# Kernel tuning notes

Measured on AMD Instinct MI355X. Metric: run time of the kernel, lower is better.

## Reference

```python
"""Hybrid decoder trunk: DEPTH layers, each with four parallel causal token mixers plus a squared-ReLU MLP.

Each layer: h = RMSNorm(x); one combined projection of h gives q/k/v for four mixers
(stick-breaking attention, dilated sliding-window attention, forgetting attention,
differential attention), FoX forget logits and per-branch gate logits. Every branch output
(256 wide) is projected to D_MODEL, the branches are merged by per-channel sigmoid gates, and
one output projection is added to the residual. Then x += W_down relu(W_up RMSNorm(x))^2.
A final RMSNorm is applied. Input x: (BATCH, SEQ, D_MODEL) float32. Output: same shape.
"""
import math
import jax, jax.numpy as jnp
from jax import lax
import numpy as np

D_MODEL = 1024
BATCH = 8
SEQ = 2048
DEPTH = 2

HEAD_DIM = 64
BLOCK_Q = 128
N_SB_HEADS = 4
DIL_PATTERNS = ((128, 1), (512, 4), (2048, 16))
N_DIL_GROUPS = len(DIL_PATTERNS)
N_DIL_HEADS = 4
N_FOX_HEADS = 4
N_DIFF_HEADS = 4
DIFF_QK_DIM = HEAD_DIM // 2
N_BRANCH = 4
BRANCH_WIDTH = 4 * HEAD_DIM
D_FF = 4 * D_MODEL
RMS_EPS = 1e-6
N_ALIBI = N_DIL_GROUPS * N_DIL_HEADS + N_DIFF_HEADS

SB_W = N_SB_HEADS * HEAD_DIM
DIL_W = N_DIL_GROUPS * N_DIL_HEADS * HEAD_DIM
FOX_W = N_FOX_HEADS * HEAD_DIM
DIFF_QK_W = N_DIFF_HEADS * 2 * DIFF_QK_DIM
DIFF_V_W = N_DIFF_HEADS * HEAD_DIM
GATE_W = N_BRANCH * D_MODEL
SPLIT_SIZES = (SB_W,) * 3 + (DIL_W,) * 3 + (FOX_W,) * 3 + (N_FOX_HEADS,) + (DIFF_QK_W, DIFF_QK_W, DIFF_V_W) + (GATE_W,)
D_IN = sum(SPLIT_SIZES)
SPLIT_OFFSETS = tuple(sum(SPLIT_SIZES[:i + 1]) for i in range(len(SPLIT_SIZES) - 1))


def rms_norm(x, g):
    xf = x.astype(jnp.float32)
    y = xf * lax.rsqrt(jnp.mean(xf * xf, axis=-1, keepdims=True) + RMS_EPS)
    return (y * g.astype(jnp.float32)).astype(x.dtype)


def alibi_slopes():
    return jnp.asarray(2.0 ** (-8.0 * np.arange(1, N_ALIBI + 1) / N_ALIBI), dtype=jnp.float32)


def _stick_breaking(q_blk, k, v, dist):
    z = jnp.einsum('bqhd,bshd->bhqs', q_blk, k).astype(jnp.float32) * (HEAD_DIM ** -0.5)
    strict = dist > 0
    log_keep = jnp.where(strict, jax.nn.log_sigmoid(-z), 0.0)
    log_between = lax.cumsum(log_keep, axis=3, reverse=True) - log_keep
    a = jnp.where(strict, jnp.exp(jax.nn.log_sigmoid(z) + log_between), 0.0)
    return jnp.einsum('bhqs,bshd->bqhd', a.astype(v.dtype), v)


def _dilated(q_blk, k, v, t_idx, slopes):
    outs, lses = [], []
    for g, (window, dil) in enumerate(DIL_PATTERNS):
        dists = dil * jnp.arange(window // dil + 1)
        idx = t_idx[:, None] - dists[None, :]
        valid = idx >= 0
        idx = jnp.maximum(idx, 0)
        kg = jnp.take(k[:, :, g], idx, axis=1)
        vg = jnp.take(v[:, :, g], idx, axis=1)
        s = jnp.einsum('bqhd,bqnhd->bhqn', q_blk[:, :, g], kg).astype(jnp.float32) * (HEAD_DIM ** -0.5)
        s = s - slopes[g][:, None, None] * dists.astype(jnp.float32)
        s = jnp.where(valid, s, -jnp.inf)
        lse = jax.nn.logsumexp(s, axis=-1)
        p = jnp.exp(s - lse[..., None])
        outs.append(jnp.einsum('bhqn,bqnhd->bqhd', p.astype(v.dtype), vg))
        lses.append(lse)
    alpha = jax.nn.softmax(jnp.stack(lses, axis=0), axis=0)
    alpha = jnp.transpose(alpha, (0, 1, 3, 2))[..., None]
    return jnp.sum(alpha.astype(v.dtype) * jnp.stack(outs, axis=0), axis=0)


def _forgetting(q_blk, k, v, cum_blk, cum, dist):
    s = jnp.einsum('bqhd,bshd->bhqs', q_blk, k).astype(jnp.float32) * (HEAD_DIM ** -0.5)
    s = s + jnp.transpose(cum_blk, (0, 2, 1))[..., None] - jnp.transpose(cum, (0, 2, 1))[:, :, None, :]
    p = jax.nn.softmax(jnp.where(dist >= 0, s, -jnp.inf), axis=-1)
    return jnp.einsum('bhqs,bshd->bqhd', p.astype(v.dtype), v)


def _differential(q_blk, k, v, dist, slopes, lam):
    s = jnp.einsum('bqhcd,bshcd->bchqs', q_blk, k).astype(jnp.float32) * (DIFF_QK_DIM ** -0.5)
    s = s - slopes[:, None, None] * dist.astype(jnp.float32)
    p = jax.nn.softmax(jnp.where(dist >= 0, s, -jnp.inf), axis=-1)
    w = p[:, 0] - lam * p[:, 1]
    return jnp.einsum('bhqs,bshd->bqhd', w.astype(v.dtype), v)


def _token_mixers(h, w_in, b_forget, lam, diff_g, diff_out_scale, slopes_dil, slopes_diff):
    bsz, seq, _ = h.shape
    proj = h @ w_in
    (qa, ka, va, qb, kb, vb, qc, kc, vc, f_logit, qd, kd, vd, gate_logit) = jnp.split(proj, SPLIT_OFFSETS, axis=-1)
    qa, ka, va = (a.reshape(bsz, seq, N_SB_HEADS, HEAD_DIM) for a in (qa, ka, va))
    qb, kb, vb = (a.reshape(bsz, seq, N_DIL_GROUPS, N_DIL_HEADS, HEAD_DIM) for a in (qb, kb, vb))
    qc, kc, vc = (a.reshape(bsz, seq, N_FOX_HEADS, HEAD_DIM) for a in (qc, kc, vc))
    qd, kd = (a.reshape(bsz, seq, N_DIFF_HEADS, 2, DIFF_QK_DIM) for a in (qd, kd))
    vd = vd.reshape(bsz, seq, N_DIFF_HEADS, HEAD_DIM)
    log_f = jax.nn.log_sigmoid(f_logit.astype(jnp.float32) + b_forget.astype(jnp.float32))
    cum = jnp.cumsum(log_f, axis=1)
    s_idx = jnp.arange(seq)

    def block(q0):
        t_idx = q0 + jnp.arange(BLOCK_Q)
        dist = t_idx[:, None] - s_idx[None, :]
        sl = lambda a: lax.dynamic_slice_in_dim(a, q0, BLOCK_Q, axis=1)
        return (_stick_breaking(sl(qa), ka, va, dist),
                _dilated(sl(qb), kb, vb, t_idx, slopes_dil),
                _forgetting(sl(qc), kc, vc, sl(cum), cum, dist),
                _differential(sl(qd), kd, vd, dist, slopes_diff, lam))

    o_a, o_b, o_c, o_d = lax.map(block, jnp.arange(seq // BLOCK_Q) * BLOCK_Q)
    unblock = lambda o: jnp.moveaxis(o, 0, 1).reshape(bsz, seq, o.shape[3], o.shape[4])
    o_d = rms_norm(unblock(o_d), diff_g) * diff_out_scale
    ys = jnp.stack([unblock(o_a), unblock(o_b), unblock(o_c), o_d], axis=2)
    return ys.reshape(bsz, seq, N_BRANCH, BRANCH_WIDTH), gate_logit


def setup_inputs(seed: int = 0) -> dict:
    key = jax.random.key(seed)
    ks = jax.random.split(key, 16)
    nrm = lambda k, shape, scale: jax.random.normal(k, shape, jnp.float32) * scale
    return {
        'x': nrm(ks[0], (BATCH, SEQ, D_MODEL), 1.0),
        'mix_norm_g': 1.0 + nrm(ks[1], (DEPTH, D_MODEL), 0.05),
        'w_in': nrm(ks[2], (DEPTH, D_MODEL, D_IN), D_MODEL ** -0.5),
        'b_forget': jax.random.uniform(ks[3], (DEPTH, N_FOX_HEADS), jnp.float32, 1.0, 4.0),
        'lambda_q1': nrm(ks[4], (DEPTH, DIFF_QK_DIM), 0.1),
        'lambda_k1': nrm(ks[5], (DEPTH, DIFF_QK_DIM), 0.1),
        'lambda_q2': nrm(ks[6], (DEPTH, DIFF_QK_DIM), 0.1),
        'lambda_k2': nrm(ks[7], (DEPTH, DIFF_QK_DIM), 0.1),
        'diff_norm_g': 1.0 + nrm(ks[8], (DEPTH, HEAD_DIM), 0.05),
        'w_branch': nrm(ks[9], (DEPTH, N_BRANCH, BRANCH_WIDTH, D_MODEL), BRANCH_WIDTH ** -0.5),
        'w_out': nrm(ks[10], (DEPTH, D_MODEL, D_MODEL), D_MODEL ** -0.5),
        'mlp_norm_g': 1.0 + nrm(ks[11], (DEPTH, D_MODEL), 0.05),
        'w_up': nrm(ks[12], (DEPTH, D_MODEL, D_FF), D_MODEL ** -0.5),
        'w_down': nrm(ks[13], (DEPTH, D_FF, D_MODEL), D_FF ** -0.5),
        'final_norm_g': 1.0 + nrm(ks[14], (D_MODEL,), 0.05),
    }


def reference(x, mix_norm_g, w_in, b_forget, lambda_q1, lambda_k1, lambda_q2, lambda_k2, diff_norm_g, w_branch, w_out, mlp_norm_g, w_up, w_down, final_norm_g):
    bsz, seq, _ = x.shape
    slopes = alibi_slopes()
    n0, n1 = N_DIL_HEADS, N_DIL_HEADS + N_DIFF_HEADS
    slopes_dil = jnp.stack([slopes[:n0], slopes[n1:n1 + N_DIL_HEADS], slopes[n1 + N_DIL_HEADS:]], axis=0)
    slopes_diff = slopes[n0:n1]
    for l in range(DEPTH):
        lambda_init = 0.8 - 0.6 * math.exp(-0.3 * l)
        lam = (jnp.exp(jnp.sum(lambda_q1[l].astype(jnp.float32) * lambda_k1[l].astype(jnp.float32)))
               - jnp.exp(jnp.sum(lambda_q2[l].astype(jnp.float32) * lambda_k2[l].astype(jnp.float32))) + lambda_init)
        h = rms_norm(x, mix_norm_g[l])
        ys, gate_logit = _token_mixers(h, w_in[l], b_forget[l], lam, diff_norm_g[l], 1.0 - lambda_init, slopes_dil, slopes_diff)
        branch = jnp.einsum('bsnc,ncd->bsnd', ys, w_branch[l])
        gates = jax.nn.sigmoid(gate_logit.reshape(bsz, seq, N_BRANCH, D_MODEL))
        x = x + jnp.sum(gates * branch, axis=2) @ w_out[l]
        h = rms_norm(x, mlp_norm_g[l])
        x = x + jnp.square(jax.nn.relu(h @ w_up[l])) @ w_down[l]
    return rms_norm(x, final_norm_g)
```

## Files before the change

### kernel.hip

```cpp
#include <hip/hip_runtime.h>
#include <hip/hip_cooperative_groups.h>
#include <cstdio>
#include <cstdint>
namespace cg = cooperative_groups;

#define LAS __attribute__((address_space(3)))
typedef unsigned short bf16_t;
typedef short bf16x8 __attribute__((ext_vector_type(8)));
typedef float f32x4 __attribute__((ext_vector_type(4)));
typedef float f32x16 __attribute__((ext_vector_type(16)));
typedef unsigned u32x4 __attribute__((ext_vector_type(4)));
typedef unsigned u32x2 __attribute__((ext_vector_type(2)));
typedef float f32x2_t __attribute__((ext_vector_type(2)));
typedef __bf16 bf16x2_t __attribute__((ext_vector_type(2)));

constexpr int DM = 1024, BATCH = 8, SEQ = 2048, DEPTH = 2, TOK = BATCH * SEQ, DFF = 4096, DIN = 8708;
constexpr int HT = TOK / 2;
constexpr int NPROJ = 35 * 256;
constexpr int LDQK = 12 * 256;
constexpr float LOG2E = 1.4426950408889634f, LN2 = 0.6931471805599453f;
constexpr float RMS_EPS = 1e-6f;

constexpr size_t MiB = 1u << 20;
constexpr size_t WS_CTL = 0, CTL_BYTES = 65536;
// ... 287 lines not shown
            for (int m = 0; m < 4; ++m) { const int row = row0 + ai * HALF + m * 16; const float s = rs[ai][m];
#pragma unroll
                for (int bj = 0; bj < 2; ++bj) { f32x4 v0 = acc[ai][bj][m][0] * s, v1 = acc[ai][bj][m][1] * s;
#pragma unroll
                    for (int i = 0; i < 4; ++i) { const float a = fmaxf(v0[i], 0.f), b = fmaxf(v1[i], 0.f); v0[i] = a * a; v1[i] = b * b; }
                    u32x4 w; w.x = cvtpk(v0[0], v0[1]); w.y = cvtpk(v0[2], v0[3]); w.z = cvtpk(v1[0], v1[1]); w.w = cvtpk(v1[2], v1[3]);
                    *(u32x4*)(H + (size_t)row * DFF + col0 + bj * HALF) = w; } }
    }
};
}

__device__ __forceinline__ int win_src(int n) {
    if (n < 3840) return n;
    if (n < 4608) return n + 4;
    if (n < 4864) return (n - 4608 < 4) ? 3840 + (n - 4608) : -1;
    return n - 4864 + 4612;
}
template <int CMAP>
__device__ __forceinline__ void transpose_item(const float* W, int K, int N, int Nsrc, const float* gain, bf16_t* WT, LAS float* scr, int item, int lane) {
    const int nblk = N / 32, kb = item / nblk, nb = item % nblk, k0 = 64 * kb, n0 = 32 * nb;
    const int n = n0 + (lane & 31); const int src = CMAP ? win_src(n) : n;
    const bool live = (src >= 0); const float* wp = W + (size_t)(k0 + (lane >> 5)) * Nsrc + (live ? src : 0); const float* gp = gain ? gain + k0 + (lane >> 5) : nullptr;
    float wv[32];
#pragma unroll
    for (int i = 0; i < 32; ++i) wv[i] = wp[(size_t)(2 * i) * Nsrc];
#pragma unroll
    for (int i = 0; i < 32; ++i) { float v = live ? wv[i] : 0.f; if (gp) v *= gp[2 * i]; scr[(2 * i + (lane >> 5)) * 33 + (lane & 31)] = v; }
    asm volatile("s_waitcnt lgkmcnt(0)" ::: "memory");
    const int c = lane & 7;
#pragma unroll
    for (int j = 0; j < 4; ++j) { const int nn = (lane >> 3) + 8 * j; const LAS float* s = scr + (8 * c) * 33 + nn;
        u32x4 o; o.x = cvtpk(s[0 * 33], s[1 * 33]); o.y = cvtpk(s[2 * 33], s[3 * 33]); o.z = cvtpk(s[4 * 33], s[5 * 33]); o.w = cvtpk(s[6 * 33], s[7 * 33]);
        *(u32x4*)(WT + (size_t)(n0 + nn) * K + k0 + 8 * c) = o; }
    asm volatile("s_waitcnt lgkmcnt(0)" ::: "memory");
}

__device__ __forceinline__ void branch_item(const float* Wn, int n, bf16_t* WBP, LAS float* scr, int item, int lane) {
    const int kb = item >> 5, nb = item & 31, k0 = 64 * kb, n0 = 32 * nb;
    const float* wp = Wn + (size_t)(k0 + (lane >> 5)) * DM + n0 + (lane & 31);
    float wv[32];
#pragma unroll
    for (int i = 0; i < 32; ++i) wv[i] = wp[(size_t)(2 * i) * DM];
#pragma unroll
    for (int i = 0; i < 32; ++i) scr[(2 * i + (lane >> 5)) * 33 + (lane & 31)] = wv[i];
    asm volatile("s_waitcnt lgkmcnt(0)" ::: "memory");
    const int c = lane & 7, bj = n & 1, pair = n >> 1;
    const u32x4 zero = {0u, 0u, 0u, 0u};
#pragma unroll
    for (int j = 0; j < 4; ++j) { const int nn = (lane >> 3) + 8 * j; const LAS float* sp = scr + (8 * c) * 33 + nn; const int d = n0 + nn;
        u32x4 o; o.x = cvtpk(sp[0 * 33], sp[1 * 33]); o.y = cvtpk(sp[2 * 33], sp[3 * 33]); o.z = cvtpk(sp[4 * 33], sp[5 * 33]); o.w = cvtpk(sp[6 * 33], sp[7 * 33]);
        bf16_t* row = WBP + ((size_t)((pair * 8 + (d >> 7)) * 256 + bj * 128 + (d & 127))) * 512 + k0 + 8 * c;
        *(u32x4*)(row + 256 * bj) = o; *(u32x4*)(row + 256 * (1 - bj)) = zero; }
    asm volatile("s_waitcnt lgkmcnt(0)" ::: "memory");
}

#define MFMA32(a, b, c) __builtin_amdgcn_mfma_f32_32x32x16_bf16((a), (b), (c), 0, 0, 0)
__device__ __forceinline__ bf16x8 ld16(const bf16_t* p) { return *(const bf16x8*)p; }
__device__ __forceinline__ bf16x8 pack8(const f32x16& s, int b) { u32x4 w; w.x = cvtpk(s[b], s[b + 1]); w.y = cvtpk(s[b + 2], s[b + 3]); w.z = cvtpk(s[b + 4], s[b + 5]); w.w = cvtpk(s[b + 6], s[b + 7]); return __builtin_bit_cast(bf16x8, w); }
__device__ __forceinline__ int crow(int r, int hi) { return (r & 3) + 8 * (r >> 2) + 4 * hi; }
__device__ __forceinline__ void store_o(bf16_t* orow, const f32x16& o0, const f32x16& o1, int hi) {
#pragma unroll
    for (int g = 0; g < 4; ++g) {
        u32x2 a; a.x = cvtpk(o0[4 * g], o0[4 * g + 1]); a.y = cvtpk(o0[4 * g + 2], o0[4 * g + 3]); *(u32x2*)(orow + 8 * g + 4 * hi) = a;
        u32x2 b; b.x = cvtpk(o1[4 * g], o1[4 * g + 1]); b.y = cvtpk(o1[4 * g + 2], o1[4 * g + 3]); *(u32x2*)(orow + 32 + 8 * g + 4 * hi) = b; }
}

struct KFrag { bf16x8 k[4]; };
struct VFrag { bf16x8 v[4]; };
__device__ __forceinline__ void k_load(KFrag& f, const bf16_t* Ks, int kb, int r32, int hi) {
    const bf16_t* kp = Ks + (size_t)(kb * 32 + r32) * LDQK + hi * 8;
#pragma unroll
    for (int ds = 0; ds < 4; ++ds) f.k[ds] = ld16(kp + ds * 16);
}
__device__ __forceinline__ void v_load(VFrag& f, const bf16_t* VTs, int kb, int r32, int hi) {
    const bf16_t* vp = VTs + (size_t)r32 * SEQ + kb * 32 + hi * 8;
    f.v[0] = ld16(vp); f.v[1] = ld16(vp + 16); f.v[2] = ld16(vp + 32 * SEQ); f.v[3] = ld16(vp + 32 * SEQ + 16);
}
__device__ __forceinline__ void q_load(bf16x8 (&qf)[4], const bf16_t* Qs, int qb, int r32, int hi) {
    const bf16_t* qp = Qs + (size_t)(qb * 32 + r32) * LDQK + hi * 8;
#pragma unroll
    for (int ds = 0; ds < 4; ++ds) qf[ds] = ld16(qp + ds * 16);
}

template <int MODE>
__device__ __forceinline__ void sm_unit(const bf16_t* Qs, const bf16_t* Ks, const bf16_t* VTs, int qb, int kb_hi, int kb_lo, float slope2, const LAS float* cl,
                                        f32x16& o0, f32x16& o1, float& m_out, float& l_out, int lane) {
    const int r32 = lane & 31, hi = lane >> 5;
    constexpr int NDS = (MODE == 2) ? 2 : 4;
    constexpr float SC2 = ((MODE == 2) ? 0.17677669529663687f : 0.125f) * LOG2E;
    bf16x8 qf[NDS];
    { const bf16_t* qp = Qs + (size_t)(qb * 32 + r32) * LDQK + hi * 8;
#pragma unroll
      for (int ds = 0; ds < NDS; ++ds) qf[ds] = ld16(qp + ds * 16); }
    bf16x8 nk[NDS];
    { const bf16_t* kp = Ks + (size_t)(kb_hi * 32 + r32) * LDQK + hi * 8;
#pragma unroll
      for (int ds = 0; ds < NDS; ++ds) nk[ds] = ld16(kp + ds * 16); }
    float m = -INFINITY, l = 0.f;
#pragma unroll
    for (int i = 0; i < 16; ++i) { o0[i] = 0.f; o1[i] = 0.f; }
    for (int kb = kb_hi; kb >= kb_lo; --kb) {
        bf16x8 ck[NDS];
#pragma unroll
        for (int ds = 0; ds < NDS; ++ds) ck[ds] = nk[ds];
        VFrag cv; v_load(cv, VTs, kb, r32, hi);
        if (kb > kb_lo) { const bf16_t* kp = Ks + (size_t)((kb - 1) * 32 + r32) * LDQK + hi * 8;
#pragma unroll
            for (int ds = 0; ds < NDS; ++ds) nk[ds] = ld16(kp + ds * 16); }
        f32x16 s;
#pragma unroll
        for (int i = 0; i < 16; ++i) s[i] = 0.f;
#pragma unroll
        for (int ds = 0; ds < NDS; ++ds) s = MFMA32(ck[ds], qf[ds], s);
        const int d0 = (qb - kb) * 32 + r32;
        if (MODE == 0) {
#pragma unroll
            for (int r = 0; r < 16; ++r) { const float v = s[r] * SC2 + cl[33 * kb + crow(r, hi)]; s[r] = (crow(r, hi) <= d0) ? v : -INFINITY; }
        } else if (MODE == 1) {
#pragma unroll
            for (int r = 0; r < 16; ++r) { const int dist = d0 - crow(r, hi); const float v = s[r] * SC2 - slope2 * (float)dist; s[r] = ((unsigned)dist <= 128u) ? v : -INFINITY; }
        } else {
#pragma unroll
            for (int r = 0; r < 16; ++r) { const int dist = d0 - crow(r, hi); const float v = s[r] * SC2 - slope2 * (float)dist; s[r] = (dist >= 0) ? v : -INFINITY; }
        }
        float mt = fmaxf(fmaxf(s[0], s[1]), fmaxf(s[2], s[3]));
#pragma unroll
        for (int r = 4; r < 16; r += 4) mt = fmaxf(mt, fmaxf(fmaxf(s[r], s[r + 1]), fmaxf(s[r + 2], s[r + 3])));
        mt = x32_max(mt);
        const float mn = fmaxf(m, mt), alpha = ex2(m - mn);
        float ps = 0.f;
#pragma unroll
        for (int r = 0; r < 16; ++r) { const float p = ex2(s[r] - mn); s[r] = p; ps += p; }
        l = l * alpha + ps; m = mn;
#pragma unroll
        for (int i = 0; i < 16; ++i) { o0[i] *= alpha; o1[i] *= alpha; }
        const bf16x8 pf0 = pack8(s, 0), pf1 = pack8(s, 8);
        o0 = MFMA32(cv.v[0], pf0, o0); o0 = MFMA32(cv.v[1], pf1, o0); o1 = MFMA32(cv.v[2], pf0, o1); o1 = MFMA32(cv.v[3], pf1, o1);
    }
    l = x32_sum(l);
    m_out = m; l_out = l;
}

__device__ __forceinline__ void sb_unit(const bf16_t* Qs, const bf16_t* Ks, const bf16_t* VTs, int qb, f32x16& o0, f32x16& o1, int lane) {
    const int r32 = lane & 31, hi = lane >> 5;
    constexpr float SC2 = 0.125f * LOG2E;
    bf16x8 qf[4]; q_load(qf, Qs, qb, r32, hi);
    KFrag nx; k_load(nx, Ks, qb, r32, hi);
    float R = 0.f;
#pragma unroll
    for (int i = 0; i < 16; ++i) { o0[i] = 0.f; o1[i] = 0.f; }
    for (int kb = qb; kb >= 0; --kb) {
        const KFrag cu = nx; VFrag cv; v_load(cv, VTs, kb, r32, hi);
        if (kb > 0) k_load(nx, Ks, kb - 1, r32, hi);
        f32x16 s;
#pragma unroll
        for (int i = 0; i < 16; ++i) s[i] = 0.f;
#pragma unroll
        for (int ds = 0; ds < 4; ++ds) s = MFMA32(cu.k[ds], qf[ds], s);
        float lk[16], ls[16];
        const int d0 = (qb - kb) * 32 + r32;
#pragma unroll
        for (int r = 0; r < 16; ++r) { const float z2 = s[r] * SC2; const float sp = fmaxf(z2, 0.f) + lg2(1.0f + ex2(-fabsf(z2))); const bool valid = crow(r, hi) < d0; lk[r] = valid ? -sp : 0.f; ls[r] = valid ? (z2 - sp) : -INFINITY; }
        float e[16], tq[4], pq[4];
#pragma unroll
        for (int g = 0; g < 4; ++g) { e[4 * g + 3] = 0.f; e[4 * g + 2] = lk[4 * g + 3]; e[4 * g + 1] = e[4 * g + 2] + lk[4 * g + 2]; e[4 * g] = e[4 * g + 1] + lk[4 * g + 1]; tq[g] = e[4 * g] + lk[4 * g]; }
#pragma unroll
        for (int g = 0; g < 4; ++g) pq[g] = x32_partner(tq[g], hi);
        float cs[4]; cs[3] = 0.f; cs[2] = tq[3] + pq[3]; cs[1] = cs[2] + (tq[2] + pq[2]); cs[0] = cs[1] + (tq[1] + pq[1]);
        const float total = cs[0] + (tq[0] + pq[0]);
#pragma unroll
        for (int g = 0; g < 4; ++g) { const float later = R + cs[g] + (hi == 0 ? pq[g] : 0.f);
#pragma unroll
            for (int i = 0; i < 4; ++i) s[4 * g + i] = ex2(ls[4 * g + i] + e[4 * g + i] + later); }
        R += total;
        const bf16x8 pf0 = pack8(s, 0), pf1 = pack8(s, 8);
        o0 = MFMA32(cv.v[0], pf0, o0); o0 = MFMA32(cv.v[1], pf1, o0); o1 = MFMA32(cv.v[2], pf0, o1); o1 = MFMA32(cv.v[3], pf1, o1);
        if (__all(R < -150.0f)) break;
    }
}

#define XB_TMO      128
#define XB_XCNT(j)  (256  + 64 * (j))
#define XB_XSUB(j)  (1280 + 64 * (j))
#define XB_XGEN(j)  (2304 + 64 * (j))
#define XB_TOP      3328
#define XB_TOPGEN   3392
#define XCD_BAR_WORDS 3456
#define XB_SPIN_CAP (1u << 18)
__device__ __forceinline__ unsigned xb_ld(unsigned* p)              { return __hip_atomic_load(p, __ATOMIC_RELAXED, __HIP_MEMORY_SCOPE_AGENT); }
__device__ __forceinline__ unsigned xb_add(unsigned* p, unsigned v) { return __hip_atomic_fetch_add(p, v, __ATOMIC_RELAXED, __HIP_MEMORY_SCOPE_AGENT); }
__device__ __forceinline__ unsigned xb_xcc_id() { return (unsigned)__builtin_amdgcn_s_getreg((3 << 11) | 20) & 0xFu; }
#define XB_SPIN(cond, bar) do { unsigned _sp = 0; while (cond) { __builtin_amdgcn_s_sleep(1); \
    if ((++_sp & 255u) == 0u) { if (xb_ld(&(bar)[XB_TMO])) break; if (_sp > XB_SPIN_CAP) { atomicAdd(&(bar)[XB_TMO], 1u); break; } } } } while (0)
__device__ __forceinline__ void xcd_barrier_complete(unsigned* bar, unsigned x, unsigned& nloc, unsigned& nx) {
    const unsigned G = gridDim.x * gridDim.y * gridDim.z;
    unsigned sum, cnt, mine, sp = 0u;
    for (;;) {
        sum = 0u; cnt = 0u; mine = 0u;
#pragma unroll
        for (unsigned j = 0; j < 16; ++j) { const unsigned c = xb_ld(&bar[XB_XCNT(j)]); sum += c; cnt += (c > 0u) ? 1u : 0u; mine = (j == x) ? c : mine; }
        if (sum == G) break;
        __builtin_amdgcn_s_sleep(1);
        if ((++sp & 255u) == 0u) { if (xb_ld(&bar[XB_TMO])) break; if (sp > XB_SPIN_CAP) { atomicAdd(&bar[XB_TMO], 1u); break; } }
    }
    nloc = mine > 0u ? mine : 1u; nx = cnt > 0u ? cnt : 1u;
}
__device__ __forceinline__ void xcd_barrier(unsigned* bar, volatile LAS unsigned* st) {
    asm volatile("s_waitcnt vmcnt(0)" ::: "memory");
    __syncthreads();
    if (threadIdx.x == 0) {
        const unsigned x = xb_xcc_id();
        __builtin_amdgcn_s_waitcnt(0);
        unsigned nloc = st[0], nx = st[1];
        if (nloc == 0u) { xcd_barrier_complete(bar, x, nloc, nx); st[0] = nloc; st[1] = nx; }
        const unsigned old = xb_add(&bar[XB_XSUB(x)], 1u);
        const unsigned gen = old / nloc;
        if (old + 1u == (gen + 1u) * nloc) {
            __builtin_amdgcn_fence(__ATOMIC_RELEASE, "agent");
            asm volatile("s_waitcnt vmcnt(0)" ::: "memory");
            const unsigned og = xb_add(&bar[XB_TOP], 1u);
            const unsigned tg = og / nx;
            if (og + 1u == (tg + 1u) * nx) xb_add(&bar[XB_TOPGEN], 1u);
            else XB_SPIN(xb_ld(&bar[XB_TOPGEN]) == tg, bar);
// ... 15 lines not shown
    const float* diff_g; const float* w_branch; const float* w_out; const float* mlp_g; const float* w_up; const float* w_down; const float* final_g;
    float* out; unsigned char* ws;
};

#ifndef REP_P1
#define REP_P1 1
#endif
#ifndef REP_P2
#define REP_P2 1
#endif
#ifndef REP_P3
#define REP_P3 1
#endif
#ifndef REP_P5
#define REP_P5 1
#endif
#ifndef REP_SYNC
#define REP_SYNC 1
#endif
#ifndef REP_CONV
#define REP_CONV 1
#endif
#define GSYNC() do { for (int rs_ = 0; rs_ < REP_SYNC; ++rs_) { KParamsPtr pb_ = OPQ_PP(); xcd_barrier((unsigned*)(pb_->ws + WS_CTL) + CW_BAR, (volatile LAS unsigned*)(lds + MISC_OFF)); } } while (0)
#define OPQ_TID() ({ int t_ = threadIdx.x; asm volatile("" : "+v"(t_)); t_; })
typedef const __attribute__((address_space(4))) Params* KParamsPtr;
#define OPQ_PP() ({ KParamsPtr p_ = (KParamsPtr)__builtin_amdgcn_kernarg_segment_ptr(); asm volatile("" : "+s"(p_)); p_; })
#define PHASE_VARS() const int tid = OPQ_TID(); const int lane = tid & 63, wave = __builtin_amdgcn_readfirstlane(tid >> 6); const int G = gridDim.x, bx = blockIdx.x; \
    const int gw = bx * NWAVES + wave, NGW = G * NWAVES; KParamsPtr PP = OPQ_PP(); unsigned char* ws = PP->ws; LAS float* scr = (LAS float*)(lds + wave * 16384); (void)lane; (void)gw; (void)NGW; (void)ws; (void)scr; (void)G; (void)bx; (void)PP

__global__ void __launch_bounds__(NWAVES * 64, 2) fwd_mega(Params P) {
    extern __shared__ __attribute__((aligned(16))) unsigned char lds_raw[];
    LAS unsigned char* lds = (LAS unsigned char*)lds_raw;
    cg::grid_group grid = cg::this_grid();
    { const int t0 = OPQ_TID(); if (t0 < 64) ((LAS unsigned*)(lds + 131072))[t0 + 64] = 0u; __syncthreads();
      if (t0 == 0) { KParamsPtr p0 = OPQ_PP(); (void)xb_add((unsigned*)(p0->ws + WS_CTL) + CW_BAR + XB_XCNT(xb_xcc_id()), 1u); } }

    {
        PHASE_VARS();
        float* X = PP->out; bf16_t* XB = (bf16_t*)(ws + WS_XB); float* SSQ = (float*)(ws + WS_SSQ);
        for (int row = gw; row < TOK; row += NGW) {
            const f32x4* xr = (const f32x4*)(PP->x + (size_t)row * DM) + lane; f32x4* xo = (f32x4*)(X + (size_t)row * DM) + lane;
            unsigned long long* o8 = (unsigned long long*)(XB + (size_t)row * DM) + lane;
            float s = 0.f;
#pragma unroll
            for (int j = 0; j < 4; ++j) { const f32x4 v = xr[64 * j]; xo[64 * j] = v; s += (v[0] * v[0] + v[1] * v[1]) + (v[2] * v[2] + v[3] * v[3]);
                o8[64 * j] = (unsigned long long)cvtpk(v[0], v[1]) | ((unsigned long long)cvtpk(v[2], v[3]) << 32); }
            s = wave_sum(s);
            if (lane < 16) SSQ[(size_t)row * 16 + lane] = (lane == 0) ? s : 0.f;
        }
    }

    for (int layer = 0; layer < DEPTH; ++layer) {
        for (int rep = 0; rep < REP_CONV; ++rep) {
            PHASE_VARS();
            bf16_t* WIN = (bf16_t*)(ws + WS_WIN); bf16_t* WB = (bf16_t*)(ws + WS_WB); bf16_t* WOUT = (bf16_t*)(ws + WS_WOUT);
            const float* w_in = PP->w_in + (size_t)layer * DM * DIN; const float* mg = PP->mix_g + (size_t)layer * DM;
            const float* wb = PP->w_branch + (size_t)layer * 4 * 256 * DM; const float* wo = PP->w_out + (size_t)layer * DM * DM;
            constexpr int I_IN = (DM / 64) * (NPROJ / 32), I_B = (256 / 64) * (DM / 32), I_O = (DM / 64) * (DM / 32);
            for (int it = gw; it < I_IN + 4 * I_B + I_O; it += NGW) {
                int r = it;
                if (r < I_IN) { transpose_item<1>(w_in, DM, NPROJ, DIN, mg, WIN, scr, r, lane); continue; } r -= I_IN;
                if (r < 4 * I_B) { const int n = r / I_B; branch_item(wb + (size_t)n * 256 * DM, n, WB, scr, r % I_B, lane); continue; } r -= 4 * I_B;
                transpose_item<0>(wo, DM, DM, DM, nullptr, WOUT, scr, r, lane);
            }
        }
        if (layer == 0) grid.sync(); else GSYNC();

        for (int half = 0; half < 2; ++half) {
#ifndef NO_P1
            for (int rep = 0; rep < REP_P1; ++rep) {
                PHASE_VARS();
                const int rb = half * HT;
                pg8::Gemm g{(const bf16_t*)(ws + WS_XB) + (size_t)rb * DM, (const bf16_t*)(ws + WS_WIN), DM, DM, DM, 0, 0};
                pg8::StaticOrder S; S.init(HT, NPROJ, G, bx);
                pg8::EpiProj E{(const float*)(ws + WS_SSQ), rb, (bf16_t*)(ws + WS_QK), (bf16_t*)(ws + WS_VT), (float*)(ws + WS_FL), (bf16_t*)(ws + WS_GATE)};
                pg8::gemm_phase<pg8::EpiProj, pg8::StaticOrder, true>(lds, g, S, E);
            }
#endif
            GSYNC();
#ifndef NO_P2
            for (int rep = 0; rep < REP_P2; ++rep) {
                PHASE_VARS();
                unsigned* ctr = (unsigned*)(ws + WS_CTL) + 64 + 512 * (layer * 2 + half + 4 * rep);
                const int r32 = lane & 31, hi = lane >> 5;
                const int xq = bx & 7;
                ctr += 64 * xq;
                for (;;) {
                    int li = 0; if (lane == 0) li = (int)atomicAdd(ctr, 1u); li = __builtin_amdgcn_readfirstlane(li);
                    if (li >= 1088) break;
                    int idx;
                    if (li < 576) { const int hl = li / 96, row = li - hl * 96; idx = row * 48 + (xq + 8 * hl); }
                    else if (li < 704) { const int i = li - 576; idx = 4608 + ((63 - (i & 63)) << 4) + (xq + 8 * (i >> 6)); }
                    else { const int i = li - 704; idx = 5632 + (xq + 8 * (i >> 6)) * 64 + (i & 63); }
                    KParamsPtr PU = OPQ_PP(); unsigned char* wsu = PU->ws;
                    bf16_t* YS = (bf16_t*)(wsu + WS_YS); bf16_t* DILO = (bf16_t*)(wsu + WS_DILO); float* LSE = (float*)(wsu + WS_LSE); const float* FL = (const float*)(wsu + WS_FL);
                    const bf16_t* QK = (const bf16_t*)(wsu + WS_QK); const bf16_t* VT = (const bf16_t*)(wsu + WS_VT);
                    if (idx < 4608) {
                        const int j = idx / 48, e = idx - j * 48, type3 = e >> 4, bh = e & 15, b = bh >> 2, h = bh & 3;
                        int qb, chunk; if (j < 64) { qb = 63 - (j >> 1); chunk = j & 1; } else { qb = 95 - j; chunk = 0; }
                        int kb_lo = 0, kb_hi = qb;
                        if (qb >= 32) { const int ks = (qb + 1) >> 1; if (chunk == 0) kb_hi = ks - 1; else kb_lo = ks; }
                        const size_t rowb = (size_t)b * SEQ; const int t = qb * 32 + r32;
                        bf16_t* SCRB = (bf16_t*)(wsu + WS_MERGED) + (size_t)(half * HT) * DM;
                        float* LSE2 = (float*)(wsu + WS_LSE2);
                        f32x16 o0, o1; float m, l; bf16_t* dst; int slot;
                        if (type3 == 2) {
                            LAS float* cl = scr;
                            const float bf = PP->b_forget[layer * 4 + h];
                            float run = 0.f;
                            if (lane <= kb_hi) {
                                const float* fp = FL + (rowb + 32 * lane) * 4 + h;
#pragma unroll 8
                                for (int i = 0; i < 32; ++i) { const float y = fp[4 * i] + bf; const float lf = fminf(y, 0.f) - __logf(1.0f + __expf(-fabsf(y))); run += lf; cl[33 * lane + i] = run; }
                            }
                            float incl = run;
#pragma unroll
                            for (int o = 1; o < 64; o <<= 1) { const float tt = __uint_as_float((unsigned)__builtin_amdgcn_ds_bpermute((lane - o) << 2, (int)__float_as_uint(incl))); if (lane >= o) incl += tt; }
                            const float excl = incl - run;
                            if (lane <= kb_hi) {
#pragma unroll 8
                                for (int i = 0; i < 32; ++i) cl[33 * lane + i] = -(cl[33 * lane + i] + excl) * LOG2E;
                            }
                            asm volatile("s_waitcnt lgkmcnt(0)" ::: "memory");
                            sm_unit<0>(QK + rowb * LDQK + 8 * 256 + h * 64, QK + rowb * LDQK + 9 * 256 + h * 64, VT + ((size_t)(b * 24 + 16 + h) * 64) * SEQ, qb, kb_hi, kb_lo, 0.f, cl, o0, o1, m, l, lane);
                            asm volatile("s_waitcnt lgkmcnt(0)" ::: "memory");
                            slot = chunk; dst = chunk ? SCRB + (rowb + t) * 256 + h * 64 : YS + (rowb + t) * DM + 512 + h * 64;
                        } else {
                            const float slope = exp2f(-8.0f * (float)(5 + h) / 16.0f);
                            sm_unit<2>(QK + rowb * LDQK + 10 * 256 + h * 64 + type3 * 32, QK + rowb * LDQK + 11 * 256 + h * 64 + type3 * 32, VT + ((size_t)(b * 24 + 20 + h) * 64) * SEQ, qb, kb_hi, kb_lo, slope * LOG2E, nullptr, o0, o1, m, l, lane);
                            slot = 2 + 2 * type3 + chunk;
                            dst = (type3 == 0 && chunk == 0) ? YS + (rowb + t) * DM + 768 + h * 64 : SCRB + (size_t)(2 * type3 + chunk) * HT * 256 + (rowb + t) * 256 + h * 64;
                        }
                        const float inv = 1.0f / l;
#pragma unroll
                        for (int i = 0; i < 16; ++i) { o0[i] *= inv; o1[i] *= inv; }
                        store_o(dst, o0, o1, hi);
                        if (hi == 0) LSE2[(rowb + t) * 24 + h * 6 + slot] = m + lg2(l);
                    } else if (idx < 5632) {
                        const int i1 = idx - 4608, qb = 63 - (i1 >> 4), bh = i1 & 15, b = bh >> 2, h = bh & 3;
                        const size_t rowb = (size_t)b * SEQ; const int t = qb * 32 + r32;
                        f32x16 o0, o1;
                        sb_unit(QK + rowb * LDQK + 0 * 256 + h * 64, QK + rowb * LDQK + 1 * 256 + h * 64, VT + ((size_t)(b * 24 + h) * 64) * SEQ, qb, o0, o1, lane);
                        store_o(YS + (rowb + t) * DM + 0 * 256 + h * 64, o0, o1, hi);
                    } else {
                        const int i2 = idx - 5632, j = i2 & 63, gh = (i2 >> 6) % 12, b = i2 / 768, gI = gh >> 2, h = gh & 3;
                        const int rsh = 2 * gI, r = 1 << rsh, sl = SEQ >> rsh, nubsh = 6 - rsh, rho = j >> nubsh, ub = j & ((1 << nubsh) - 1);
                        const int sidx = (gI == 0) ? h : (gI == 1 ? 8 + h : 12 + h);
                        const float slope = exp2f(-8.0f * (float)(sidx + 1) / 16.0f);
                        const size_t rowb = (size_t)b * SEQ + (size_t)rho * sl;
                        f32x16 o0, o1; float m, l;
                        const int kb_lo = (ub - 4 > 0) ? ub - 4 : 0;
                        sm_unit<1>(QK + rowb * LDQK + (2 + gI) * 256 + h * 64, QK + rowb * LDQK + (5 + gI) * 256 + h * 64,
                                   VT + ((size_t)(b * 24 + 4 + 4 * gI + h) * 64) * SEQ + (size_t)rho * sl, ub, ub, kb_lo, slope * (float)r * LOG2E, nullptr, o0, o1, m, l, lane);
                        const float inv = 1.0f / l;
#pragma unroll
                        for (int i = 0; i < 16; ++i) { o0[i] *= inv; o1[i] *= inv; }
                        const int u = ub * 32 + r32; const size_t tok = (size_t)b * SEQ + (size_t)u * r + rho;
                        store_o(DILO + tok * 768 + gI * 256 + h * 64, o0, o1, hi);
                        if (hi == 0) LSE[tok * 12 + gI * 4 + h] = (m + lg2(l)) * LN2;
                    }
                }
            }
#endif
            GSYNC();
            {
                PHASE_VARS();
                const float lam_init = (layer == 0) ? 0.2f : 0.35550906759093115f;
                float lam;
                { const float a = (lane < 32) ? PP->lq1[layer * 32 + lane] * PP->lk1[layer * 32 + lane] : 0.f, b = (lane < 32) ? PP->lq2[layer * 32 + lane] * PP->lk2[layer * 32 + lane] : 0.f;
                  lam = __expf(wave_sum(a)) - __expf(wave_sum(b)) + lam_init; }
                bf16_t* YS = (bf16_t*)(ws + WS_YS); const bf16_t* DILO = (const bf16_t*)(ws + WS_DILO); const float* LSE = (const float*)(ws + WS_LSE);
                const bf16_t* SCRB = (const bf16_t*)(ws + WS_MERGED) + (size_t)(half * HT) * DM; const float* LSE2 = (const float*)(ws + WS_LSE2);
                const int h = lane >> 4, dq = (lane & 15) * 4;
                const f32x4 dgv = *(const f32x4*)(PP->diff_g + layer * 64 + dq);
                for (int row = gw; row < HT; row += NGW) {
                    const bool split = ((row & (SEQ - 1)) >> 5) >= 32;
                    {
                        const float l0 = LSE[(size_t)row * 12 + h], l1 = LSE[(size_t)row * 12 + 4 + h], l2 = LSE[(size_t)row * 12 + 8 + h];
                        const float mx = fmaxf(l0, fmaxf(l1, l2)); const float e0 = __expf(l0 - mx), e1 = __expf(l1 - mx), e2 = __expf(l2 - mx); const float inv = 1.0f / (e0 + e1 + e2);
                        const u32x2 a = *(const u32x2*)(DILO + (size_t)row * 768 + 4 * lane), b = *(const u32x2*)(DILO + (size_t)row * 768 + 256 + 4 * lane), c = *(const u32x2*)(DILO + (size_t)row * 768 + 512 + 4 * lane);
                        const float w0 = e0 * inv, w1 = e1 * inv, w2 = e2 * inv;
                        u32x2 o; o.x = cvtpk(w0 * bflo(a.x) + w1 * bflo(b.x) + w2 * bflo(c.x), w0 * bfhi(a.x) + w1 * bfhi(b.x) + w2 * bfhi(c.x));
                        o.y = cvtpk(w0 * bflo(a.y) + w1 * bflo(b.y) + w2 * bflo(c.y), w0 * bfhi(a.y) + w1 * bfhi(b.y) + w2 * bfhi(c.y));
                        *(u32x2*)(YS + (size_t)row * DM + 256 + 4 * lane) = o;
                    }
                    const float* ls = LSE2 + (size_t)row * 24 + h * 6;
                    const u32x2 f0 = *(const u32x2*)(YS + (size_t)row * DM + 512 + 4 * lane), a0 = *(const u32x2*)(YS + (size_t)row * DM + 768 + 4 * lane);
                    const u32x2 b0 = *(const u32x2*)(SCRB + (size_t)2 * HT * 256 + (size_t)row * 256 + 4 * lane);
                    float fv[4] = {bflo(f0.x), bfhi(f0.x), bflo(f0.y), bfhi(f0.y)}, av[4] = {bflo(a0.x), bfhi(a0.x), bflo(a0.y), bfhi(a0.y)}, bv[4] = {bflo(b0.x), bfhi(b0.x), bflo(b0.y), bfhi(b0.y)};
                    if (split) {
                        const u32x2 f1 = *(const u32x2*)(SCRB + (size_t)row * 256 + 4 * lane), a1 = *(const u32x2*)(SCRB + (size_t)1 * HT * 256 + (size_t)row * 256 + 4 * lane), b1 = *(const u32x2*)(SCRB + (size_t)3 * HT * 256 + (size_t)row * 256 + 4 * lane);
                        const float lf0 = ls[0], lf1 = ls[1], la0 = ls[2], la1 = ls[3], lb0 = ls[4], lb1 = ls[5];
                        { const float mx = fmaxf(lf0, lf1), e0 = ex2(lf0 - mx), e1 = ex2(lf1 - mx), inv = 1.0f / (e0 + e1), w0 = e0 * inv, w1 = e1 * inv;
                          fv[0] = w0 * fv[0] + w1 * bflo(f1.x); fv[1] = w0 * fv[1] + w1 * bfhi(f1.x); fv[2] = w0 * fv[2] + w1 * bflo(f1.y); fv[3] = w0 * fv[3] + w1 * bfhi(f1.y); }
                        { const float mx = fmaxf(la0, la1), e0 = ex2(la0 - mx), e1 = ex2(la1 - mx), inv = 1.0f / (e0 + e1), w0 = e0 * inv, w1 = e1 * inv;
                          av[0] = w0 * av[0] + w1 * bflo(a1.x); av[1] = w0 * av[1] + w1 * bfhi(a1.x); av[2] = w0 * av[2] + w1 * bflo(a1.y); av[3] = w0 * av[3] + w1 * bfhi(a1.y); }
                        { const float mx = fmaxf(lb0, lb1), e0 = ex2(lb0 - mx), e1 = ex2(lb1 - mx), inv = 1.0f / (e0 + e1), w0 = e0 * inv, w1 = e1 * inv;
                          bv[0] = w0 * bv[0] + w1 * bflo(b1.x); bv[1] = w0 * bv[1] + w1 * bfhi(b1.x); bv[2] = w0 * bv[2] + w1 * bflo(b1.y); bv[3] = w0 * bv[3] + w1 * bfhi(b1.y); }
                        u32x2 fo; fo.x = cvtpk(fv[0], fv[1]); fo.y = cvtpk(fv[2], fv[3]);
                        *(u32x2*)(YS + (size_t)row * DM + 512 + 4 * lane) = fo;
                    }
                    float dv[4]; float ss = 0.f;
#pragma unroll
                    for (int i = 0; i < 4; ++i) { dv[i] = av[i] - lam * bv[i]; ss += dv[i] * dv[i]; }
                    ss += swz_xor<1>(ss); ss += swz_xor<2>(ss); ss += swz_xor<4>(ss); ss += swz_xor<8>(ss);
                    const float rn = __builtin_amdgcn_rsqf(ss * (1.0f / 64.0f) + RMS_EPS) * (1.0f - lam_init);
                    u32x2 dout; dout.x = cvtpk(dv[0] * rn * dgv[0], dv[1] * rn * dgv[1]); dout.y = cvtpk(dv[2] * rn * dgv[2], dv[3] * rn * dgv[3]);
                    *(u32x2*)(YS + (size_t)row * DM + 768 + 4 * lane) = dout;
                }
            }
            GSYNC();
#ifndef NO_P3
            for (int rep = 0; rep < REP_P3; ++rep) {
                PHASE_VARS();
                pg8::Gemm g{(const bf16_t*)(ws + WS_YS), (const bf16_t*)(ws + WS_WB), DM, 512, 512, 512 * 2, (long)8 * 256 * 512 * 2};
                pg8::BranchOrder S{bx, G};
                pg8::EpiBranch E{(const bf16_t*)(ws + WS_GATE), (bf16_t*)(ws + WS_MERGED), half * HT};
                pg8::gemm_phase<pg8::EpiBranch, pg8::BranchOrder, false>(lds, g, S, E);
            }
#endif
            GSYNC();
        }
#ifndef NO_P4
        for (int rep = 0; rep < REP_CONV; ++rep) {
            PHASE_VARS();
            bf16_t* WUP = (bf16_t*)(ws + WS_WUP); bf16_t* WDN = (bf16_t*)(ws + WS_WDN);
            const float* wu = PP->w_up + (size_t)layer * DM * DFF; const float* wd = PP->w_down + (size_t)layer * DFF * DM; const float* mg = PP->mlp_g + (size_t)layer * DM;
            constexpr int I_U = (DM / 64) * (DFF / 32), I_D = (DFF / 64) * (DM / 32);
// ... 78 lines not shown
```

Measured before the change: 2.251 ms.

## Process two query blocks per work item in FoX/diff attention and skip interior masking

FoX and differential attention work items now cover 64 query rows (two 32-row blocks), so each loaded K/V fragment is reused across both query blocks. This halves the number of work items in that part of the queue and halves K/V traffic. The per-step softmax is split into a masked variant used only on diagonal or window-edge blocks and an unmasked variant for interior blocks, with the ALiBi bias term folded into the running max. The cost is more registers per wave, which may lower occupancy, and fewer, larger work items, which can make load balancing coarser.

```diff
diff --git a/kernel.hip b/kernel.hip
--- a/kernel.hip
+++ b/kernel.hip
@@ -393,12 +393,46 @@
     for (int ds = 0; ds < 4; ++ds) qf[ds] = ld16(qp + ds * 16);
 }
 
+template <int MODE, bool MASK, int NDS>
+__device__ __forceinline__ void sm_step(const bf16x8 (&ck)[NDS], const bf16x8 (&qf)[NDS], const VFrag& cv, float slope2, const LAS float* cl, int kb, int d0,
+                                        float& m, float& l, f32x16& o0, f32x16& o1, int hi) {
+    constexpr float SC2 = ((MODE == 2) ? 0.17677669529663687f : 0.125f) * LOG2E;
+    f32x16 s;
+#pragma unroll
+    for (int i = 0; i < 16; ++i) s[i] = 0.f;
+#pragma unroll
+    for (int ds = 0; ds < NDS; ++ds) s = MFMA32(ck[ds], qf[ds], s);
+#define KC(r) (((r) & 3) + 8 * ((r) >> 2))
+    int dh = d0 - 4 * hi; asm volatile("" : "+v"(dh));
+    float sl = slope2; asm volatile("" : "+v"(sl));
+    const LAS float* clk = cl + 33 * kb + 4 * hi; if (MODE == 0) asm volatile("" : "+v"(clk));
+    const float base = (MODE == 0) ? 0.f : -sl * (float)dh;
+#pragma unroll
+    for (int r = 0; r < 16; ++r) {
+        float v = (MODE == 0) ? fmaf(s[r], SC2, clk[KC(r)]) : fmaf(s[r], SC2, sl * (float)KC(r));
+        if (MASK) { const int dist = dh - KC(r); const bool valid = (MODE == 1) ? ((unsigned)dist <= 128u) : (dist >= 0); v = valid ? v : -INFINITY; }
+        s[r] = v;
+    }
+#undef KC
+    float mt = fmaxf(fmaxf(s[0], s[1]), fmaxf(s[2], s[3]));
+#pragma unroll
+    for (int r = 4; r < 16; r += 4) mt = fmaxf(mt, fmaxf(fmaxf(s[r], s[r + 1]), fmaxf(s[r + 2], s[r + 3])));
+    mt = x32_max(mt + base);
+    const float mn = fmaxf(m, mt), alpha = ex2(m - mn), c = mn - base;
+    float ps = 0.f;
+#pragma unroll
+    for (int r = 0; r < 16; ++r) { const float p = ex2(s[r] - c); s[r] = p; ps += p; }
+    l = l * alpha + ps; m = mn;
+#pragma unroll
+    for (int i = 0; i < 16; ++i) { o0[i] *= alpha; o1[i] *= alpha; }
+    const bf16x8 pf0 = pack8(s, 0), pf1 = pack8(s, 8);
+    o0 = MFMA32(cv.v[0], pf0, o0); o0 = MFMA32(cv.v[1], pf1, o0); o1 = MFMA32(cv.v[2], pf0, o1); o1 = MFMA32(cv.v[3], pf1, o1);
+}
 template <int MODE>
 __device__ __forceinline__ void sm_unit(const bf16_t* Qs, const bf16_t* Ks, const bf16_t* VTs, int qb, int kb_hi, int kb_lo, float slope2, const LAS float* cl,
                                         f32x16& o0, f32x16& o1, float& m_out, float& l_out, int lane) {
     const int r32 = lane & 31, hi = lane >> 5;
     constexpr int NDS = (MODE == 2) ? 2 : 4;
-    constexpr float SC2 = ((MODE == 2) ? 0.17677669529663687f : 0.125f) * LOG2E;
     bf16x8 qf[NDS];
     { const bf16_t* qp = Qs + (size_t)(qb * 32 + r32) * LDQK + hi * 8;
 #pragma unroll
@@ -418,38 +452,52 @@
         if (kb > kb_lo) { const bf16_t* kp = Ks + (size_t)((kb - 1) * 32 + r32) * LDQK + hi * 8;
 #pragma unroll
             for (int ds = 0; ds < NDS; ++ds) nk[ds] = ld16(kp + ds * 16); }
-        f32x16 s;
-#pragma unroll
-        for (int i = 0; i < 16; ++i) s[i] = 0.f;
-#pragma unroll
-        for (int ds = 0; ds < NDS; ++ds) s = MFMA32(ck[ds], qf[ds], s);
         const int d0 = (qb - kb) * 32 + r32;
-        if (MODE == 0) {
-#pragma unroll
-            for (int r = 0; r < 16; ++r) { const float v = s[r] * SC2 + cl[33 * kb + crow(r, hi)]; s[r] = (crow(r, hi) <= d0) ? v : -INFINITY; }
-        } else if (MODE == 1) {
-#pragma unroll
-            for (int r = 0; r < 16; ++r) { const int dist = d0 - crow(r, hi); const float v = s[r] * SC2 - slope2 * (float)dist; s[r] = ((unsigned)dist <= 128u) ? v : -INFINITY; }
-        } else {
-#pragma unroll
-            for (int r = 0; r < 16; ++r) { const int dist = d0 - crow(r, hi); const float v = s[r] * SC2 - slope2 * (float)dist; s[r] = (dist >= 0) ? v : -INFINITY; }
-        }
-        float mt = fmaxf(fmaxf(s[0], s[1]), fmaxf(s[2], s[3]));
-#pragma unroll
-        for (int r = 4; r < 16; r += 4) mt = fmaxf(mt, fmaxf(fmaxf(s[r], s[r + 1]), fmaxf(s[r + 2], s[r + 3])));
-        mt = x32_max(mt);
-        const float mn = fmaxf(m, mt), alpha = ex2(m - mn);
-        float ps = 0.f;
-#pragma unroll
-        for (int r = 0; r < 16; ++r) { const float p = ex2(s[r] - mn); s[r] = p; ps += p; }
-        l = l * alpha + ps; m = mn;
-#pragma unroll
-        for (int i = 0; i < 16; ++i) { o0[i] *= alpha; o1[i] *= alpha; }
-        const bf16x8 pf0 = pack8(s, 0), pf1 = pack8(s, 8);
-        o0 = MFMA32(cv.v[0], pf0, o0); o0 = MFMA32(cv.v[1], pf1, o0); o1 = MFMA32(cv.v[2], pf0, o1); o1 = MFMA32(cv.v[3], pf1, o1);
+        const bool edge = (MODE == 1) ? (kb == qb || kb + 4 <= qb) : (kb == qb);
+        if (edge) sm_step<MODE, true, NDS>(ck, qf, cv, slope2, cl, kb, d0, m, l, o0, o1, hi);
+        else      sm_step<MODE, false, NDS>(ck, qf, cv, slope2, cl, kb, d0, m, l, o0, o1, hi);
     }
     l = x32_sum(l);
     m_out = m; l_out = l;
+}
+
+template <int MODE>
+__device__ __forceinline__ void sm_unit64(const bf16_t* Qs, const bf16_t* Ks, const bf16_t* VTs, int Q, int kb_hi, int kb_lo, float slope2, const LAS float* cl,
+                                          f32x16 (&o)[2][2], float (&m)[2], float (&l)[2], int lane) {
+    const int r32 = lane & 31, hi = lane >> 5;
+    constexpr int NDS = (MODE == 2) ? 2 : 4;
+    bf16x8 qf[2][NDS];
+#pragma unroll
+    for (int i = 0; i < 2; ++i) { const bf16_t* qp = Qs + (size_t)((2 * Q + i) * 32 + r32) * LDQK + hi * 8;
+#pragma unroll
+        for (int ds = 0; ds < NDS; ++ds) qf[i][ds] = ld16(qp + ds * 16); }
+    bf16x8 nk[NDS];
+    { const bf16_t* kp = Ks + (size_t)(kb_hi * 32 + r32) * LDQK + hi * 8;
+#pragma unroll
+      for (int ds = 0; ds < NDS; ++ds) nk[ds] = ld16(kp + ds * 16); }
+#pragma unroll
+    for (int i = 0; i < 2; ++i) { m[i] = -INFINITY; l[i] = 0.f;
+#pragma unroll
+        for (int k = 0; k < 16; ++k) { o[i][0][k] = 0.f; o[i][1][k] = 0.f; } }
+    for (int kb = kb_hi; kb >= kb_lo; --kb) {
+        bf16x8 ck[NDS];
+#pragma unroll
+        for (int ds = 0; ds < NDS; ++ds) ck[ds] = nk[ds];
+        VFrag cv; v_load(cv, VTs, kb, r32, hi);
+        if (kb > kb_lo) { const bf16_t* kp = Ks + (size_t)((kb - 1) * 32 + r32) * LDQK + hi * 8;
+#pragma unroll
+            for (int ds = 0; ds < NDS; ++ds) nk[ds] = ld16(kp + ds * 16); }
+#pragma unroll
+        for (int i = 0; i < 2; ++i) {
+            const int qbi = 2 * Q + i;
+            if (kb <= qbi) {
+                const int d0 = (qbi - kb) * 32 + r32;
+                if (kb == qbi) sm_step<MODE, true, NDS>(ck, qf[i], cv, slope2, cl, kb, d0, m[i], l[i], o[i][0], o[i][1], hi);
+                else           sm_step<MODE, false, NDS>(ck, qf[i], cv, slope2, cl, kb, d0, m[i], l[i], o[i][0], o[i][1], hi);
+            }
+        }
+    }
+    l[0] = x32_sum(l[0]); l[1] = x32_sum(l[1]);
 }
 
 __device__ __forceinline__ void sb_unit(const bf16_t* Qs, const bf16_t* Ks, const bf16_t* VTs, int qb, f32x16& o0, f32x16& o1, int lane) {
@@ -631,28 +679,29 @@
             for (int rep = 0; rep < REP_P2; ++rep) {
                 PHASE_VARS();
                 unsigned* ctr = (unsigned*)(ws + WS_CTL) + 64 + 512 * (layer * 2 + half + 4 * rep);
-                const int r32 = lane & 31, hi = lane >> 5;
                 const int xq = bx & 7;
                 ctr += 64 * xq;
                 for (;;) {
                     int li = 0; if (lane == 0) li = (int)atomicAdd(ctr, 1u); li = __builtin_amdgcn_readfirstlane(li);
-                    if (li >= 1088) break;
+                    if (li >= 800) break;
                     int idx;
-                    if (li < 576) { const int hl = li / 96, row = li - hl * 96; idx = row * 48 + (xq + 8 * hl); }
-                    else if (li < 704) { const int i = li - 576; idx = 4608 + ((63 - (i & 63)) << 4) + (xq + 8 * (i >> 6)); }
-                    else { const int i = li - 704; idx = 5632 + (xq + 8 * (i >> 6)) * 64 + (i & 63); }
+                    if (li < 288) { const int hl = li / 48, row = li - hl * 48; idx = row * 48 + (xq + 8 * hl); }
+                    else if (li < 416) { const int i = li - 288; idx = 2304 + ((63 - (i & 63)) << 4) + (xq + 8 * (i >> 6)); }
+                    else { const int i = li - 416; idx = 3328 + (xq + 8 * (i >> 6)) * 64 + (i & 63); }
+                    int lane_u = lane; asm volatile("" : "+v"(lane_u));
+                    const int lane = lane_u, r32 = lane & 31, hi = lane >> 5;
                     KParamsPtr PU = OPQ_PP(); unsigned char* wsu = PU->ws;
                     bf16_t* YS = (bf16_t*)(wsu + WS_YS); bf16_t* DILO = (bf16_t*)(wsu + WS_DILO); float* LSE = (float*)(wsu + WS_LSE); const float* FL = (const float*)(wsu + WS_FL);
                     const bf16_t* QK = (const bf16_t*)(wsu + WS_QK); const bf16_t* VT = (const bf16_t*)(wsu + WS_VT);
-                    if (idx < 4608) {
+                    if (idx < 2304) {
                         const int j = idx / 48, e = idx - j * 48, type3 = e >> 4, bh = e & 15, b = bh >> 2, h = bh & 3;
-                        int qb, chunk; if (j < 64) { qb = 63 - (j >> 1); chunk = j & 1; } else { qb = 95 - j; chunk = 0; }
-                        int kb_lo = 0, kb_hi = qb;
-                        if (qb >= 32) { const int ks = (qb + 1) >> 1; if (chunk == 0) kb_hi = ks - 1; else kb_lo = ks; }
-                        const size_t rowb = (size_t)b * SEQ; const int t = qb * 32 + r32;
+                        int Q, chunk; if (j < 32) { Q = 31 - (j >> 1); chunk = j & 1; } else { Q = 47 - j; chunk = 0; }
+                        int kb_lo = 0, kb_hi = 2 * Q + 1;
+                        if (Q >= 16) { if (chunk == 0) kb_hi = Q; else kb_lo = Q + 1; }
+                        const size_t rowb = (size_t)b * SEQ;
                         bf16_t* SCRB = (bf16_t*)(wsu + WS_MERGED) + (size_t)(half * HT) * DM;
                         float* LSE2 = (float*)(wsu + WS_LSE2);
-                        f32x16 o0, o1; float m, l; bf16_t* dst; int slot;
+                        f32x16 o[2][2]; float m[2], l[2]; int slot;
                         if (type3 == 2) {
                             LAS float* cl = scr;
                             const float bf = PP->b_forget[layer * 4 + h];
@@ -664,35 +713,41 @@
                             }
                             float incl = run;
 #pragma unroll
-                            for (int o = 1; o < 64; o <<= 1) { const float tt = __uint_as_float((unsigned)__builtin_amdgcn_ds_bpermute((lane - o) << 2, (int)__float_as_uint(incl))); if (lane >= o) incl += tt; }
+                            for (int o_ = 1; o_ < 64; o_ <<= 1) { const float tt = __uint_as_float((unsigned)__builtin_amdgcn_ds_bpermute((lane - o_) << 2, (int)__float_as_uint(incl))); if (lane >= o_) incl += tt; }
                             const float excl = incl - run;
                             if (lane <= kb_hi) {
 #pragma unroll 8
                                 for (int i = 0; i < 32; ++i) cl[33 * lane + i] = -(cl[33 * lane + i] + excl) * LOG2E;
                             }
                             asm volatile("s_waitcnt lgkmcnt(0)" ::: "memory");
-                            sm_unit<0>(QK + rowb * LDQK + 8 * 256 + h * 64, QK + rowb * LDQK + 9 * 256 + h * 64, VT + ((size_t)(b * 24 + 16 + h) * 64) * SEQ, qb, kb_hi, kb_lo, 0.f, cl, o0, o1, m, l, lane);
+                            sm_unit64<0>(QK + rowb * LDQK + 8 * 256 + h * 64, QK + rowb * LDQK + 9 * 256 + h * 64, VT + ((size_t)(b * 24 + 16 + h) * 64) * SEQ, Q, kb_hi, kb_lo, 0.f, cl, o, m, l, lane);
                             asm volatile("s_waitcnt lgkmcnt(0)" ::: "memory");
-                            slot = chunk; dst = chunk ? SCRB + (rowb + t) * 256 + h * 64 : YS + (rowb + t) * DM + 512 + h * 64;
+                            slot = chunk;
                         } else {
                             const float slope = exp2f(-8.0f * (float)(5 + h) / 16.0f);
-                            sm_unit<2>(QK + rowb * LDQK + 10 * 256 + h * 64 + type3 * 32, QK + rowb * LDQK + 11 * 256 + h * 64 + type3 * 32, VT + ((size_t)(b * 24 + 20 + h) * 64) * SEQ, qb, kb_hi, kb_lo, slope * LOG2E, nullptr, o0, o1, m, l, lane);
+                            sm_unit64<2>(QK + rowb * LDQK + 10 * 256 + h * 64 + type3 * 32, QK + rowb * LDQK + 11 * 256 + h * 64 + type3 * 32, VT + ((size_t)(b * 24 + 20 + h) * 64) * SEQ, Q, kb_hi, kb_lo, slope * LOG2E, nullptr, o, m, l, lane);
                             slot = 2 + 2 * type3 + chunk;
-                            dst = (type3 == 0 && chunk == 0) ? YS + (rowb + t) * DM + 768 + h * 64 : SCRB + (size_t)(2 * type3 + chunk) * HT * 256 + (rowb + t) * 256 + h * 64;
                         }
-                        const float inv = 1.0f / l;
-#pragma unroll
-                        for (int i = 0; i < 16; ++i) { o0[i] *= inv; o1[i] *= inv; }
-                        store_o(dst, o0, o1, hi);
-                        if (hi == 0) LSE2[(rowb + t) * 24 + h * 6 + slot] = m + lg2(l);
-                    } else if (idx < 5632) {
-                        const int i1 = idx - 4608, qb = 63 - (i1 >> 4), bh = i1 & 15, b = bh >> 2, h = bh & 3;
+#pragma unroll
+                        for (int i = 0; i < 2; ++i) {
+                            const int t = (2 * Q + i) * 32 + r32;
+                            bf16_t* dst;
+                            if (type3 == 2) dst = chunk ? SCRB + (rowb + t) * 256 + h * 64 : YS + (rowb + t) * DM + 512 + h * 64;
+                            else dst = (type3 == 0 && chunk == 0) ? YS + (rowb + t) * DM + 768 + h * 64 : SCRB + (size_t)(2 * type3 + chunk) * HT * 256 + (rowb + t) * 256 + h * 64;
+                            const float inv = 1.0f / l[i];
+#pragma unroll
+                            for (int k = 0; k < 16; ++k) { o[i][0][k] *= inv; o[i][1][k] *= inv; }
+                            store_o(dst, o[i][0], o[i][1], hi);
+                            if (hi == 0) LSE2[(rowb + t) * 24 + h * 6 + slot] = m[i] + lg2(l[i]);
+                        }
+                    } else if (idx < 3328) {
+                        const int i1 = idx - 2304, qb = 63 - (i1 >> 4), bh = i1 & 15, b = bh >> 2, h = bh & 3;
                         const size_t rowb = (size_t)b * SEQ; const int t = qb * 32 + r32;
                         f32x16 o0, o1;
                         sb_unit(QK + rowb * LDQK + 0 * 256 + h * 64, QK + rowb * LDQK + 1 * 256 + h * 64, VT + ((size_t)(b * 24 + h) * 64) * SEQ, qb, o0, o1, lane);
                         store_o(YS + (rowb + t) * DM + 0 * 256 + h * 64, o0, o1, hi);
                     } else {
-                        const int i2 = idx - 5632, j = i2 & 63, gh = (i2 >> 6) % 12, b = i2 / 768, gI = gh >> 2, h = gh & 3;
+                        const int i2 = idx - 3328, j = i2 & 63, gh = (i2 >> 6) % 12, b = i2 / 768, gI = gh >> 2, h = gh & 3;
                         const int rsh = 2 * gI, r = 1 << rsh, sl = SEQ >> rsh, nubsh = 6 - rsh, rho = j >> nubsh, ub = j & ((1 << nubsh) - 1);
                         const int sidx = (gI == 0) ? h : (gI == 1 ? 8 + h : 12 + h);
                         const float slope = exp2f(-8.0f * (float)(sidx + 1) / 16.0f);
```

New measurement: 2.125 ms. -5.6%, faster.
